# Kernel optimization log

Hardware: AMD Instinct MI355X
Metric: run time of the kernel (lower is better)

Reference implementation:

```python
import jax, jax.numpy as jnp
from jax import lax
import numpy as np

D_MODEL = 1024
BATCH = 8
SEQ = 2048
DEPTH = 2
DEC_BATCH = 128
DEC_SEQ = 1
PAST_LEN = 16384

N_EVEN = (DEPTH + 1) // 2
N_ODD = DEPTH // 2
CONV_CH = D_MODEL // 2
CONV_K = 31
DN_HEAD_DIM = 128
DN_HEADS = (D_MODEL // 2) // DN_HEAD_DIM
DN_WIDTH = DN_HEADS * DN_HEAD_DIM
QKV_CH = 3 * DN_WIDTH
SC_K = 4
DN_CHUNK = 64
EVEN_IN = 3 * CONV_CH + QKV_CH + DN_WIDTH + 2 * DN_HEADS
EVEN_MIX = CONV_CH + DN_WIDTH
EVEN_SPLITS = (CONV_CH, 2 * CONV_CH, 3 * CONV_CH, 3 * CONV_CH + QKV_CH,
               3 * CONV_CH + QKV_CH + DN_WIDTH, 3 * CONV_CH + QKV_CH + DN_WIDTH + DN_HEADS)
POOL_WINDOWS = (2, 4, 8, 16)
POOL_WIDTH = D_MODEL
POOL_GROUP = POOL_WIDTH // len(POOL_WINDOWS)
POOL_BUF = max(POOL_WINDOWS) - 1
N_MEM = 256
XA_HEADS = 4
XA_HEAD_DIM = D_MODEL // XA_HEADS
XA_WIDTH = XA_HEADS * XA_HEAD_DIM
EPS = 1e-6


def rms_norm(x, g):
    xf = x.astype(jnp.float32)
    y = xf * lax.rsqrt(jnp.mean(xf * xf, axis=-1, keepdims=True) + EPS)
    return y.astype(x.dtype) * g.astype(x.dtype)


def layer_norm(x, g, b):
    xf = x.astype(jnp.float32)
    xc = xf - jnp.mean(xf, axis=-1, keepdims=True)
    y = xc * lax.rsqrt(jnp.mean(xc * xc, axis=-1, keepdims=True) + EPS)
    return y.astype(x.dtype) * g.astype(x.dtype) + b.astype(x.dtype)


def l2_normalize(x):
    return x * lax.rsqrt(jnp.sum(x * x, axis=-1, keepdims=True) + EPS)


def causal_depthwise_conv(x, buf, w):
    k_len, ch = w.shape
    xp = jnp.concatenate([buf.astype(x.dtype), x], axis=1)
    y = lax.conv_general_dilated(xp, w.astype(x.dtype)[:, None, :], window_strides=(1,), padding='VALID',
                                 dimension_numbers=('NWC', 'WIO', 'NWC'), feature_group_count=ch)
    return y, xp[:, xp.shape[1] - (k_len - 1):]


def gated_delta_chunked(q, k, v, g, beta, s0):
    b, t, h, dk = q.shape
    dv = v.shape[-1]
    c = DN_CHUNK
    n = t // c

    def blocks(a):
        return jnp.moveaxis(a.reshape((b, n, c, h) + a.shape[3:]), 3, 1)

    q, k, v, g, beta = blocks(q * dk ** -0.5), blocks(k), blocks(v), blocks(g), blocks(beta)
    gc = jnp.cumsum(g, axis=-1)
    incl = jnp.tril(jnp.ones((c, c), dtype=bool))
    strict = jnp.tril(jnp.ones((c, c), dtype=bool), -1)
    diff = gc[..., :, None] - gc[..., None, :]
    decay = jnp.where(incl, jnp.exp(jnp.where(incl, diff, 0.0)), 0.0)
    kb = k * beta[..., None]
    a_low = jnp.where(strict, jnp.einsum('bhnid,bhnjd->bhnij', kb, k) * decay, 0.0)
    rhs = jnp.concatenate([v * beta[..., None], kb * jnp.exp(gc)[..., None]], axis=-1)
    sol = lax.linalg.triangular_solve(a_low + jnp.eye(c, dtype=a_low.dtype), rhs, left_side=True,
                                      lower=True, unit_diagonal=True)
    u, w = sol[..., :dv], sol[..., dv:]
    qk = jnp.where(incl, jnp.einsum('bhnid,bhnjd->bhnij', q, k) * decay, 0.0)
    q_dec = q * jnp.exp(gc)[..., None]
    k_dec = k * jnp.exp(gc[..., -1:] - gc)[..., None]
    g_last = jnp.exp(gc[..., -1])

    def step(s, xs):
        u_n, w_n, qd_n, kd_n, qk_n, gl_n = xs
        v_new = u_n - jnp.einsum('bhcd,bhde->bhce', w_n, s)
        o_n = jnp.einsum('bhcd,bhde->bhce', qd_n, s) + jnp.einsum('bhcj,bhje->bhce', qk_n, v_new)
        s = s * gl_n[..., None, None] + jnp.einsum('bhcd,bhce->bhde', kd_n, v_new)
        return s, o_n

    xs = tuple(jnp.moveaxis(a, 2, 0) for a in (u, w, q_dec, k_dec, qk, g_last))
    s_fin, o = lax.scan(step, s0, xs)
    o = jnp.transpose(o, (1, 0, 3, 2, 4)).reshape(b, t, h, dv)
    return o, s_fin


def gated_delta_recurrent(q, k, v, g, beta, s0):
    q = q * q.shape[-1] ** -0.5

    def step(s, xs):
        q_t, k_t, v_t, g_t, b_t = xs
        s = s * jnp.exp(g_t)[..., None, None]
        v_new = (v_t - jnp.einsum('bhd,bhde->bhe', k_t, s)) * b_t[..., None]
        s = s + jnp.einsum('bhd,bhe->bhde', k_t, v_new)
        return s, jnp.einsum('bhd,bhde->bhe', q_t, s)

    xs = tuple(jnp.moveaxis(a, 1, 0) for a in (q, k, v, g, beta))
    s_fin, o = lax.scan(step, s0, xs)
    return jnp.moveaxis(o, 0, 1), s_fin


def even_mixer(h, conv_buf, qkv_buf, s0, w_in, dw_w, dw_b, ln_g, ln_b, sc_w, a_log, dt_bias, dn_g, w_out,
               recurrent):
    b, t, _ = h.shape
    p = h @ w_in
    glu_val, glu_gate, gate_a, qkv, z, beta_l, a_l = jnp.split(p, EVEN_SPLITS, axis=-1)
    c, conv_buf_new = causal_depthwise_conv(glu_val * jax.nn.sigmoid(glu_gate), conv_buf, dw_w)
    c = jax.nn.silu(layer_norm(c + dw_b.astype(c.dtype), ln_g, ln_b))
    a_out = c * jax.nn.silu(gate_a)
    qkv_c, qkv_buf_new = causal_depthwise_conv(qkv, qkv_buf, sc_w)
    qkv_c = jax.nn.silu(qkv_c).astype(jnp.float32).reshape(b, t, 3, DN_HEADS, DN_HEAD_DIM)
    q = l2_normalize(qkv_c[:, :, 0])
    k = l2_normalize(qkv_c[:, :, 1])
    v = qkv_c[:, :, 2]
    beta = jax.nn.sigmoid(beta_l.astype(jnp.float32))
    g = -jnp.exp(a_log.astype(jnp.float32)) * jax.nn.softplus(a_l.astype(jnp.float32) + dt_bias.astype(jnp.float32))
    delta = gated_delta_recurrent if recurrent else gated_delta_chunked
    o, s_new = delta(q, k, v, g, beta, s0.astype(jnp.float32))
    o = rms_norm(o, dn_g) * jax.nn.silu(z.astype(jnp.float32).reshape(b, t, DN_HEADS, DN_HEAD_DIM))
    b_out = o.reshape(b, t, DN_WIDTH).astype(h.dtype)
    y = jnp.concatenate([a_out, b_out], axis=-1) @ w_out
    return y, conv_buf_new, qkv_buf_new, s_new.astype(s0.dtype)


def causal_multiscale_pool(u, buf, start_pos):
    b, t, ch = u.shape
    up = jnp.concatenate([buf.astype(u.dtype), u], axis=1)
    cs = jnp.cumsum(up.astype(jnp.float32), axis=1)
    cs = jnp.concatenate([jnp.zeros((b, 1, ch), jnp.float32), cs], axis=1)
    pos = start_pos + jnp.arange(t)
    end = cs[:, POOL_BUF + 1:POOL_BUF + 1 + t]
    means = []
    for gi, win in enumerate(POOL_WINDOWS):
        sl = slice(gi * POOL_GROUP, (gi + 1) * POOL_GROUP)
        begin = cs[:, POOL_BUF + 1 - win:POOL_BUF + 1 - win + t, sl]
        cnt = jnp.minimum(pos + 1, win).astype(jnp.float32)
        means.append((end[..., sl] - begin) / cnt[None, :, None])
    pooled = jnp.concatenate(means, axis=-1) - u.astype(jnp.float32)
    return pooled.astype(u.dtype), up[:, up.shape[1] - POOL_BUF:]


def odd_mixer(h, pool_buf, w_in, w_pool, b_pool, scale, w_out, start_pos):
    b, t, _ = h.shape
    u, gate = jnp.split(h @ w_in, 2, axis=-1)
    pooled, buf_new = causal_multiscale_pool(u, pool_buf, start_pos)
    z = jnp.einsum('btgc,gcd->btgd', pooled.reshape(b, t, len(POOL_WINDOWS), POOL_GROUP), w_pool) + b_pool
    z = z.reshape(b, t, POOL_WIDTH) * scale * jax.nn.silu(gate)
    return z @ w_out, buf_new


def memory_cross_attention(h, mk, mv, wq, wo):
    b, t, _ = h.shape
    q = (h @ wq).reshape(b, t, XA_HEADS, XA_HEAD_DIM)
    s = jnp.einsum('bthd,bmhd->bhtm', q, mk.astype(q.dtype)).astype(jnp.float32) * XA_HEAD_DIM ** -0.5
    pr = jax.nn.softmax(s, axis=-1).astype(q.dtype)
    o = jnp.einsum('bhtm,bmhd->bthd', pr, mv.astype(q.dtype)).reshape(b, t, XA_WIDTH)
    return o @ wo


def trunk(x, conv_bufs, qkv_bufs, dn_states, pool_bufs, mem_k, mem_v, prm, start_pos, recurrent):
    new_conv, new_qkv, new_dn, new_pool = [], [], [], []
    for l in range(DEPTH):
        h = rms_norm(x, prm['norm_mix'][l])
        if l % 2 == 0:
            e = l // 2
            y, cb, qb, st = even_mixer(h, conv_bufs[e], qkv_bufs[e], dn_states[e], prm['w_in_even'][e],
                                       prm['dw_w'][e], prm['dw_b'][e], prm['ln_a_g'][e], prm['ln_a_b'][e],
                                       prm['sc_w'][e], prm['a_log'][e], prm['dt_bias'][e],
                                       prm['dn_norm_g'][e], prm['w_out_even'][e], recurrent)
            new_conv.append(cb)
            new_qkv.append(qb)
            new_dn.append(st)
        else:
            o = l // 2
            y, pb = odd_mixer(h, pool_bufs[o], prm['w_in_odd'][o], prm['w_pool'][o], prm['b_pool'][o],
                              prm['pool_scale'][o], prm['w_out_odd'][o], start_pos)
            new_pool.append(pb)
        x = x + y
        h = rms_norm(x, prm['norm_xattn'][l])
        x = x + memory_cross_attention(h, mem_k[l], mem_v[l], prm['w_xq'][l], prm['w_xo'][l])
    y = rms_norm(x, prm['norm_final'])
    return y, jnp.stack(new_conv), jnp.stack(new_qkv), jnp.stack(new_dn), jnp.stack(new_pool)


def setup_inputs(seed: int = 0) -> dict:
    key = jax.random.key(seed)
    ks = jax.random.split(key, 40)

    def nrm(k, shape, scale):
        return jax.random.normal(k, shape, jnp.float32) * scale

    dt = jnp.exp(jax.random.uniform(ks[20], (N_EVEN, DN_HEADS), jnp.float32, np.log(1e-3), np.log(1e-1)))
    return {
        'x_prompt': nrm(ks[0], (BATCH, SEQ, D_MODEL), 1.0),
        'x_sample': nrm(ks[1], (DEC_BATCH, DEC_SEQ, D_MODEL), 1.0),
        'state_conv_a': nrm(ks[2], (N_EVEN, DEC_BATCH, CONV_K - 1, CONV_CH), 0.5),
        'state_qkv_conv': nrm(ks[3], (N_EVEN, DEC_BATCH, SC_K - 1, QKV_CH), 1.0),
        'state_delta': nrm(ks[4], (N_EVEN, DEC_BATCH, DN_HEADS, DN_HEAD_DIM, DN_HEAD_DIM), 0.1),
        'state_pool': nrm(ks[5], (N_ODD, DEC_BATCH, POOL_BUF, POOL_WIDTH), 1.0),
        'cache_mem_k': nrm(ks[6], (DEPTH, DEC_BATCH, N_MEM, XA_HEADS, XA_HEAD_DIM), 1.0),
        'cache_mem_v': nrm(ks[7], (DEPTH, DEC_BATCH, N_MEM, XA_HEADS, XA_HEAD_DIM), 1.0),
        'mem_prompt': nrm(ks[8], (BATCH, N_MEM, D_MODEL), 1.0),
        'norm_mix': 1.0 + nrm(ks[9], (DEPTH, D_MODEL), 0.02),
# ... rest of the reference not shown
```

## Files before the change

kernel.hip:

```cpp
#include <hip/hip_runtime.h>
#include <hip/hip_cooperative_groups.h>
#include <cstdio>
namespace cg = cooperative_groups;

#define DI __device__ __forceinline__
typedef unsigned short bfr;
using bf16x8 = __attribute__((ext_vector_type(8))) short;
using f32x16 = __attribute__((ext_vector_type(16))) float;
typedef __bf16 bf2_t __attribute__((ext_vector_type(2)));
typedef float fl2_t __attribute__((ext_vector_type(2)));
typedef unsigned u32x4 __attribute__((ext_vector_type(4)));
#define MFMA32(a, b, c) __builtin_amdgcn_mfma_f32_32x32x16_bf16((a), (b), (c), 0, 0, 0)

constexpr int NROW = 16512;
constexpr int NPR = 16384;
constexpr int DM = 1024;
constexpr int EIN = 3592, EINP = 3584;
constexpr float EPSF = 1e-6f;

constexpr size_t O_Y = 0;
constexpr size_t O_CONVP = 16777216 + 131072;
constexpr size_t O_QKVP = O_CONVP + 122880;
constexpr size_t O_DELTAP = O_QKVP + 36864;
constexpr size_t O_POOLP = O_DELTAP + 524288;
// ... 5 lines not shown
constexpr size_t O_POOLS = O_DELTAS + 8388608;

struct Params {
  const float *x_prompt, *x_sample, *state_conv_a, *state_qkv_conv, *state_delta, *state_pool, *cache_k, *cache_v, *mem_prompt;
  const float *norm_mix, *norm_xattn, *norm_final, *w_in_even, *w_out_even, *dw_w, *dw_b, *ln_a_g, *ln_a_b, *sc_w, *a_log,
      *dt_bias, *dn_norm_g, *w_in_odd, *w_pool, *b_pool, *pool_scale, *w_out_odd, *w_xq, *w_xk, *w_xv, *w_xo;
  float* out;
  float *X, *QKV, *BGR, *BG, *CONV, *ODN, *U, *GL, *SS;
  bfr *H, *PB, *MIX, *ACT2, *ACT3, *KB, *VT, *MPB;
  bfr *WtInE, *WtOutE, *WtInO, *WtPool, *WtOutO, *WtXq, *WtXk, *WtXv, *WtXo;
  uint4 *WN, *QD, *KD, *QKF;
  unsigned* bar;
  int phase_lo, phase_hi;
};

DI unsigned pack2(float a, float b) {
  fl2_t f = {a, b};
  bf2_t r = __builtin_convertvector(f, bf2_t);
  return __builtin_bit_cast(unsigned, r);
}
DI bfr f2bf(float a) { return (bfr)(pack2(a, 0.f) & 0xffffu); }
DI float bf2f(bfr u) { return __uint_as_float(((unsigned)u) << 16); }
DI float bflo(unsigned u) { return __uint_as_float(u << 16); }
DI float bfhi(unsigned u) { return __uint_as_float(u & 0xffff0000u); }
DI float sigmoidf_(float x) { return 1.0f / (1.0f + __expf(-x)); }
DI float siluf_(float x) { return x / (1.0f + __expf(-x)); }
#define DPPF(v, ctrl, rmask) __builtin_bit_cast(float, __builtin_amdgcn_update_dpp(0, __builtin_bit_cast(int, (v)), (ctrl), (rmask), 0xf, false))
DI float row16_sum(float v) {
  v += DPPF(v, 0xB1, 0xf);
  v += DPPF(v, 0x4E, 0xf);
// ... 79 lines not shown
      const unsigned tg = og / nx;
      if (og + 1u == (tg + 1u) * nx) xb_add(&bar[XB_TOPGEN], 1u);
      else XB_SPIN(xb_ld(&bar[XB_TOPGEN]) == tg, bar);
      __builtin_amdgcn_fence(__ATOMIC_ACQUIRE, "agent");
      xb_add(&bar[XB_XGEN(b.x)], 1u);
      asm volatile("s_waitcnt vmcnt(0)" ::: "memory");
    } else {
      XB_SPIN(xb_ld(&bar[XB_XGEN(b.x)]) == gen, bar);
      __builtin_amdgcn_fence(__ATOMIC_ACQUIRE, "agent");
      asm volatile("s_waitcnt vmcnt(0)" ::: "memory");
    }
  }
  __syncthreads();
}

DI void gemm_mainloop(const bfr* __restrict__ A, int lda, const bfr* __restrict__ Bt, int ldb, int K, int m0, int n0, char* smem, f32x16 (&acc)[2][2]) {
  bfr* As = (bfr*)smem;
  bfr* Bs = As + 128 * 72;
  const int tid = threadIdx.x, lane = tid & 63, wid = tid >> 6, wr = wid >> 1, wc = wid & 1;
  const int r = lane & 31, hl = lane >> 5;
#pragma unroll
  for (int i = 0; i < 2; ++i)
#pragma unroll
    for (int j = 0; j < 2; ++j)
#pragma unroll
      for (int q = 0; q < 16; ++q) acc[i][j][q] = 0.f;
  u32x4 ra[4], rb[4];
  const int nk = K >> 6;
  const bfr* Ab = A + (size_t)m0 * lda;
  const bfr* Bb = Bt + (size_t)n0 * ldb;
#pragma unroll
  for (int i = 0; i < 4; ++i) {
    int chunk = tid + i * 256, row = chunk >> 3, c8 = chunk & 7;
    ra[i] = *(const u32x4*)(Ab + (size_t)row * lda + c8 * 8);
    rb[i] = *(const u32x4*)(Bb + (size_t)row * ldb + c8 * 8);
  }
  for (int kt = 0; kt < nk; ++kt) {
    __syncthreads();
#pragma unroll
    for (int i = 0; i < 4; ++i) {
      int chunk = tid + i * 256, row = chunk >> 3, c8 = chunk & 7;
      *(u32x4*)(As + row * 72 + c8 * 8) = ra[i];
      *(u32x4*)(Bs + row * 72 + c8 * 8) = rb[i];
    }
    __syncthreads();
    if (kt + 1 < nk) {
#pragma unroll
      for (int i = 0; i < 4; ++i) {
        int chunk = tid + i * 256, row = chunk >> 3, c8 = chunk & 7;
        ra[i] = *(const u32x4*)(Ab + (size_t)row * lda + (kt + 1) * 64 + c8 * 8);
        rb[i] = *(const u32x4*)(Bb + (size_t)row * ldb + (kt + 1) * 64 + c8 * 8);
      }
    }
#pragma unroll
    for (int ks = 0; ks < 4; ++ks) {
      bf16x8 af[2], bfg[2];
#pragma unroll
      for (int i = 0; i < 2; ++i) {
        af[i] = *(const bf16x8*)(As + (wr * 64 + i * 32 + r) * 72 + ks * 16 + hl * 8);
        bfg[i] = *(const bf16x8*)(Bs + (wc * 64 + i * 32 + r) * 72 + ks * 16 + hl * 8);
      }
#pragma unroll
      for (int i = 0; i < 2; ++i)
#pragma unroll
        for (int j = 0; j < 2; ++j) acc[i][j] = MFMA32(af[i], bfg[j], acc[i][j]);
    }
  }
}

template <class Epi>
DI void gemm_tile(const bfr* __restrict__ A, int lda, const bfr* __restrict__ Bt, int ldb, int K, int m0, int n0, char* smem, Epi epi) {
  f32x16 acc[2][2];
  gemm_mainloop(A, lda, Bt, ldb, K, m0, n0, smem, acc);
  const int lane = threadIdx.x & 63, wid = threadIdx.x >> 6, wr = wid >> 1, wc = wid & 1, r = lane & 31, hl = lane >> 5;
#pragma unroll
  for (int i = 0; i < 2; ++i)
#pragma unroll
    for (int j = 0; j < 2; ++j)
#pragma unroll
      for (int q = 0; q < 16; ++q) {
        int row = m0 + wr * 64 + i * 32 + crow(q, hl);
        int col = n0 + wc * 64 + j * 32 + r;
        epi(row, col, acc[i][j][q]);
      }
  __syncthreads();
}
template <class Epi, class RowF>
DI void gemm_tile_rs(const bfr* __restrict__ A, int lda, const bfr* __restrict__ Bt, int ldb, int K, int m0, int n0, char* smem, Epi epi, RowF rowf) {
  f32x16 acc[2][2];
  gemm_mainloop(A, lda, Bt, ldb, K, m0, n0, smem, acc);
  const int lane = threadIdx.x & 63, wid = threadIdx.x >> 6, wr = wid >> 1, wc = wid & 1, r = lane & 31, hl = lane >> 5;
#pragma unroll
  for (int i = 0; i < 2; ++i)
#pragma unroll
    for (int q = 0; q < 16; ++q) {
      int row = m0 + wr * 64 + i * 32 + crow(q, hl);
      float rs = 0.f;
#pragma unroll
      for (int j = 0; j < 2; ++j) {
        int col = n0 + wc * 64 + j * 32 + r;
        float v = epi(row, col, acc[i][j][q]);
        rs += v * v;
      }
      rs += __shfl_xor(rs, 16);
      rs += __shfl_xor(rs, 8);
      rs += __shfl_xor(rs, 4);
      rs += __shfl_xor(rs, 2);
      rs += __shfl_xor(rs, 1);
      if (r == 0) rowf(row, rs);
    }
  __syncthreads();
}

template <bool RS, class Epi, class RowF>
DI void gemm_sample(const bfr* __restrict__ A, int lda, const bfr* __restrict__ Bt, int ldb, int K, int N, char* smem, Epi epi, RowF rowf) {
  const int tid = threadIdx.x, lane = tid & 63, wid = tid >> 6, r = lane & 31, hl = lane >> 5;
  float* red = (float*)smem;
  const int nun = 4 * (N >> 5);
  for (int u = blockIdx.x; u < nun; u += gridDim.x) {
    const int mu = u & 3, nu = u >> 2;
    const int kq = K >> 2, k0 = wid * kq;
    const bfr* ap = A + (size_t)(NPR + mu * 32 + r) * lda + k0 + hl * 8;
    const bfr* bp = Bt + (size_t)(nu * 32 + r) * ldb + k0 + hl * 8;
    f32x16 acc;
#pragma unroll
    for (int q = 0; q < 16; ++q) acc[q] = 0.f;
    if (K == 1024) {
#pragma unroll
      for (int ks = 0; ks < 16; ++ks) {
        bf16x8 af = *(const bf16x8*)(ap + ks * 16);
        bf16x8 bf = *(const bf16x8*)(bp + ks * 16);
        acc = MFMA32(af, bf, acc);
      }
    } else {
      for (int ks = 0; ks < (kq >> 4); ++ks) {
        bf16x8 af = *(const bf16x8*)(ap + ks * 16);
        bf16x8 bf = *(const bf16x8*)(bp + ks * 16);
        acc = MFMA32(af, bf, acc);
      }
    }
#pragma unroll
    for (int q = 0; q < 16; ++q) red[(wid * 16 + q) * 64 + lane] = acc[q];
    __syncthreads();
#pragma unroll
    for (int e = 0; e < 4; ++e) {
      const int q = wid + e * 4;
      const float v = red[q * 64 + lane] + red[(16 + q) * 64 + lane] + red[(32 + q) * 64 + lane] + red[(48 + q) * 64 + lane];
      const int row = NPR + mu * 32 + crow(q, hl), col = nu * 32 + r;
      float x = epi(row, col, v);
      if (RS) {
        float s2 = half32_sum_hi(x * x);
        if (r == 31) rowf(row, s2);
      }
    }
    __syncthreads();
  }
}

DI void transpose_tile(const float* __restrict__ W, int ldw, bfr* __restrict__ Wt, int ldt, int k0, int n0, float* sm, int nvalid = 1 << 30) {
  const int tid = threadIdx.x;
#pragma unroll
  for (int i = 0; i < 16; ++i) {
    int idx = tid + i * 256, kk = idx >> 6, nn = idx & 63;
    sm[kk * 65 + nn] = (n0 + nn < nvalid) ? W[(size_t)(k0 + kk) * ldw + n0 + nn] : 0.f;
  }
  __syncthreads();
#pragma unroll
  for (int i = 0; i < 8; ++i) {
    int idx = tid + i * 256, nn = idx >> 5, kp = idx & 31;
    float a = sm[(2 * kp) * 65 + nn], b = sm[(2 * kp + 1) * 65 + nn];
    *(unsigned*)(Wt + (size_t)(n0 + nn) * ldt + k0 + 2 * kp) = pack2(a, b);
  }
  __syncthreads();
}

DI void phase_prep(const Params& p, char* smem) {
  float* sm = (float*)smem;
  for (int tt = blockIdx.x; tt < 4032 + 32; tt += gridDim.x) {
    int t = tt - 32;
    if (tt < 928) {
      int kt = tt / 58, nt = tt % 58;
      transpose_tile(p.w_in_even, EIN, p.WtInE, 1024, kt * 64, nt * 64, sm, EIN);
    } else if (t < 1152) {
      int u = t - 896;
      transpose_tile(p.w_out_even, 1024, p.WtOutE, 1024, (u >> 4) * 64, (u & 15) * 64, sm);
    } else if (t < 1664) {
      int u = t - 1152;
      transpose_tile(p.w_in_odd, 2048, p.WtInO, 1024, (u >> 5) * 64, (u & 31) * 64, sm);
    } else if (t < 1728) {
      int u = t - 1664, g = u >> 4, v = u & 15;
      transpose_tile(p.w_pool + (size_t)g * 65536, 256, p.WtPool + (size_t)g * 65536, 256, (v >> 2) * 64, (v & 3) * 64, sm);
    } else if (t < 1984) {
      int u = t - 1728;
      transpose_tile(p.w_out_odd, 1024, p.WtOutO, 1024, (u >> 4) * 64, (u & 15) * 64, sm);
    } else {
      int u = t - 1984, m = u >> 8, v = u & 255;
      int which = m >> 1, l = m & 1;
      const float* src = (which == 0 ? p.w_xq : which == 1 ? p.w_xk : which == 2 ? p.w_xv : p.w_xo) + (size_t)l * 1048576;
      bfr* dst = (which == 0 ? p.WtXq : which == 1 ? p.WtXk : which == 2 ? p.WtXv : p.WtXo) + (size_t)l * 1048576;
      transpose_tile(src, 1024, dst, 1024, (v >> 4) * 64, (v & 15) * 64, sm);
    }
  }
  {
    for (int i = blockIdx.x * 256 + threadIdx.x; i < 4 * NROW; i += gridDim.x * 256) p.SS[i] = 0.f;
    const int n4 = 2048 * 1024 / 4;
    for (int i = blockIdx.x * 256 + threadIdx.x; i < n4; i += gridDim.x * 256) {
      float4 v = ((const float4*)p.mem_prompt)[i];
      uint2 o;
      o.x = pack2(v.x, v.y);
      o.y = pack2(v.z, v.w);
      ((uint2*)p.MPB)[i] = o;
    }
  }
  {
    const int lane = threadIdx.x & 63, wid = threadIdx.x >> 6;
    float* wT = (float*)smem;
    for (int i = threadIdx.x; i < 2048; i += 256) {
      const int k = i >> 1, hf = i & 1;
      float4 w = *(const float4*)(p.w_in_even + (size_t)k * EIN + EINP + hf * 4);
      wT[(hf * 4 + 0) * 1024 + k] = w.x; wT[(hf * 4 + 1) * 1024 + k] = w.y;
      wT[(hf * 4 + 2) * 1024 + k] = w.z; wT[(hf * 4 + 3) * 1024 + k] = w.w;
    }
    __syncthreads();
    for (int row = blockIdx.x * 4 + wid; row < NROW; row += gridDim.x * 4) {
      const float* xr = row < NPR ? p.x_prompt + (size_t)row * DM : p.x_sample + (size_t)(row - NPR) * DM;
      float4 v[4];
      float ss = 0.f;
#pragma unroll
      for (int j = 0; j < 4; ++j) {
        v[j] = ((const float4*)xr)[j * 64 + lane];
        ss += v[j].x * v[j].x + v[j].y * v[j].y + v[j].z * v[j].z + v[j].w * v[j].w;
      }
// ... 53 lines not shown
}

DI void phase_final_norm(const Params& p) {
  const float* ss = p.SS + 3 * NROW;
  for (int i = blockIdx.x * 256 + threadIdx.x; i < NROW * 256; i += gridDim.x * 256) {
    const int row = i >> 8, c4 = i & 255;
    float4 v = ((const float4*)p.X)[i];
    float4 g = ((const float4*)p.norm_final)[c4];
    const float inv = rsqrtf(ss[row] * (1.0f / 1024.0f) + EPSF);
    float4 o = {v.x * inv * g.x, v.y * inv * g.y, v.z * inv * g.z, v.w * inv * g.w};
    ((float4*)(p.out + O_Y))[i] = o;
  }
}

DI void phase_gemm_in_even(const Params& p, char* smem) {
  const int NT1 = 128 * 28, NT2 = 4 * 128;
  {
    bfr* PB = p.PB;
    gemm_sample<false>(p.H, 1024, p.WtInE, 1024, 1024, EINP, smem,
                       [=](int row, int col, float v) -> float { PB[(size_t)row * EINP + col] = f2bf(v); return 0.f; },
                       [=](int, float) {});
  }
  for (int t = blockIdx.x; t < NT1 + NT2; t += gridDim.x) {
    if (t < NT1) {
      int mt = t / 28, nt = t % 28;
      bfr* PB = p.PB;
      gemm_tile(p.H, 1024, p.WtInE, 1024, 1024, mt * 128, nt * 128, smem,
                [=](int row, int col, float v) { PB[(size_t)row * EINP + col] = f2bf(v); });
    } else {
      int u = t - NT1, gsel = u >> 7, v = u & 127, mt = v >> 3, nt = v & 7;
      int isv = gsel >> 1, l = gsel & 1;
      if (!isv) {
        float* o = p.out + O_MEMK + (size_t)l * 2097152;
        bfr* kb = p.KB + (size_t)l * 2097152;
        gemm_tile(p.MPB, 1024, p.WtXk + (size_t)l * 1048576, 1024, 1024, mt * 128, nt * 128, smem,
                  [=](int row, int col, float v) {
                    o[(size_t)row * 1024 + col] = v;
                    kb[(size_t)row * 1024 + col] = f2bf(v);
                  });
      } else {
        float* o = p.out + O_MEMV + (size_t)l * 2097152;
        bfr* vt = p.VT + (size_t)l * 2097152;
        gemm_tile(p.MPB, 1024, p.WtXv + (size_t)l * 1048576, 1024, 1024, mt * 128, nt * 128, smem,
                  [=](int row, int col, float v) {
                    o[(size_t)row * 1024 + col] = v;
                    int b = row >> 8, mem = row & 255, h = col >> 8, dim = col & 255;
                    int ks = mem >> 4, ml = mem & 15, hl2 = (ml >> 2) & 1, j = ((ml >> 3) << 2) | (ml & 3);
                    int dt = dim >> 5, rr = dim & 31;
                    size_t off = ((((size_t)(b * 4 + h) * 8 + dt) * 16 + ks) * 64 + hl2 * 32 + rr) * 8 + j;
                    vt[off] = f2bf(v);
                  });
      }
    }
  }
}

template <bool IS_P, bool EDGE>
DI void qkv_token(const Params& p, int row, int lane) {
  const int t = row & 2047, b = row >> 11, s = row - NPR;
#pragma unroll 6
  for (int grp = 0; grp < 12; ++grp) {
    const int ch = grp * 128 + lane * 2;
    float x0[4], x1[4];
    if (IS_P) {
      unsigned u[4];
// ... 46 lines not shown
  }
  if (lane < 4) {
    float bl = p.BGR[(size_t)row * 8 + lane], al = p.BGR[(size_t)row * 8 + 4 + lane];
    float beta = sigmoidf_(bl);
    float xx = al + p.dt_bias[lane];
    float sp = xx > 20.f ? xx : log1pf(__expf(xx));
    float g = -__expf(p.a_log[lane]) * sp;
    p.BG[(size_t)row * 8 + lane] = beta;
    p.BG[(size_t)row * 8 + 4 + lane] = g;
  }
}

template <int G0>
DI void qkv_run4_half(const Params& p, int row0, int lane) {
  const int t0 = row0 & 2047, b = row0 >> 11;
  unsigned u[6][7];
  float2 w[6][4];
#pragma unroll
  for (int i = 0; i < 7; ++i) {
    const int rr = (i >= 3 || t0 > 0) ? (row0 - 3 + i) : row0;
    const bfr* rp = p.PB + (size_t)rr * EINP + 1536 + G0 * 128 + lane * 2;
#pragma unroll
    for (int g = 0; g < 6; ++g) u[g][i] = *(const unsigned*)(rp + g * 128);
  }
#pragma unroll
  for (int j = 0; j < 4; ++j) {
    const float* wp = p.sc_w + (size_t)j * 1536 + G0 * 128 + lane * 2;
#pragma unroll
    for (int g = 0; g < 6; ++g) w[g][j] = *(const float2*)(wp + g * 128);
  }
  const float hm = (t0 > 0) ? 1.f : 0.f;
#pragma unroll
  for (int k = 0; k < 4; ++k) {
    const int row = row0 + k;
#pragma unroll
    for (int g = 0; g < 6; ++g) {
      const int grp = G0 + g;
      const int ch = grp * 128 + lane * 2;
      float a0 = 0.f, a1 = 0.f;
#pragma unroll
      for (int j = 0; j < 4; ++j) {
        const int i = k + j;
        const float m = (i >= 3) ? 1.f : hm;
        a0 += w[g][j].x * (bflo(u[g][i]) * m);
        a1 += w[g][j].y * (bfhi(u[g][i]) * m);
      }
      float y0 = siluf_(a0), y1 = siluf_(a1);
      if (grp < 8) {
        float ss = wave_sum(y0 * y0 + y1 * y1);
        float inv = rsqrtf(ss + EPSF);
        if (grp < 4) inv *= 0.08838834764831845f;
        y0 *= inv; y1 *= inv;
      }
      float2 o = {y0, y1};
      *(float2*)(p.QKV + (size_t)row * 1536 + ch) = o;
      if (t0 == 2044 && k >= 1) {
        float2 c = {bflo(u[g][k + 3]), bfhi(u[g][k + 3])};
        *(float2*)(p.out + O_QKVP + ((size_t)b * 3 + (k - 1)) * 1536 + ch) = c;
      }
    }
  }
}
DI void qkv_run4(const Params& p, int row0, int lane) {
  qkv_run4_half<0>(p, row0, lane);
  qkv_run4_half<6>(p, row0, lane);
  if (lane < 16) {
    const int row = row0 + (lane >> 2), hd = lane & 3;
    float bl = p.BGR[(size_t)row * 8 + hd], al = p.BGR[(size_t)row * 8 + 4 + hd];
    float beta = sigmoidf_(bl);
    float xx = al + p.dt_bias[hd];
    float sp = xx > 20.f ? xx : log1pf(__expf(xx));
    float g = -__expf(p.a_log[hd]) * sp;
    p.BG[(size_t)row * 8 + hd] = beta;
    p.BG[(size_t)row * 8 + 4 + hd] = g;
  }
}

DI void conv_a_prompt_item(const Params& p, int item, float* sm) {
  const int half = item & 1, tile = (item >> 1) & 63, b = item >> 7;
  const int tid = threadIdx.x, c = half * 256 + tid, t0 = tile * 32;
// ... 448 lines not shown
      for (int hh = 0; hh < 4; ++hh) {
        const int ch = hh * 128 + lane * 2;
        float ss = wave_sum(o[k][hh].x * o[k][hh].x + o[k][hh].y * o[k][hh].y);
        float inv = rsqrtf(ss * (1.0f / 128.0f) + EPSF);
        float y0 = o[k][hh].x * inv * g.x * siluf_(bflo(zu[k][hh]));
        float y1 = o[k][hh].y * inv * g.y * siluf_(bfhi(zu[k][hh]));
        if (k == 0 || has1) *(unsigned*)(p.MIX + (size_t)rows[k] * 1024 + 512 + ch) = pack2(y0, y1);
      }
  }
}

template <bool FIRST, bool HAS_H>
DI void phase_gemm_resid(const Params& p, const bfr* A, const bfr* Wt, const float* gnext, float* ss, char* smem) {
  float* X = p.X;
  bfr* Hn = p.H;
  const int lane = threadIdx.x & 63, wid = threadIdx.x >> 6, wr = wid >> 1, wc = wid & 1, r = lane & 31, hl = lane >> 5;
  {
    const float* xs = p.x_sample - (size_t)NPR * 1024;
    gemm_sample<true>(A, 1024, Wt, 1024, 1024, 1024, smem,
                      [=](int row, int col, float v) -> float {
                        const size_t o = (size_t)row * 1024 + col;
                        const float xn = (FIRST ? xs[o] : X[o]) + v;
                        X[o] = xn;
                        if (HAS_H) Hn[o] = f2bf(xn * gnext[col]);
                        return xn;
                      },
                      [=](int row, float s2) { unsafeAtomicAdd(ss + row, s2); });
  }
  for (int t = blockIdx.x; t < 128 * 8; t += gridDim.x) {
    const int mt = t >> 3, nt = t & 7, m0 = mt * 128, n0 = nt * 128;
    f32x16 acc[2][2];
    gemm_mainloop(A, 1024, Wt, 1024, 1024, m0, n0, smem, acc);
    const float* xsrc = FIRST ? ((m0 < NPR) ? p.x_prompt : p.x_sample - (size_t)NPR * 1024) : X;
    const int rbase = m0 + wr * 64 + 4 * hl, cbase = n0 + wc * 64 + r;
    float g0 = 0.f, g1 = 0.f;
    if (HAS_H) { g0 = gnext[cbase]; g1 = gnext[cbase + 32]; }
#pragma unroll
    for (int i = 0; i < 2; ++i) {
      float xo[2][16];
#pragma unroll
      for (int j = 0; j < 2; ++j)
#pragma unroll
        for (int q = 0; q < 16; ++q)
          xo[j][q] = xsrc[(size_t)(rbase + i * 32 + crow(q, 0)) * 1024 + cbase + j * 32];
      float rs[16];
#pragma unroll
      for (int q = 0; q < 16; ++q) {
        const size_t o = (size_t)(rbase + i * 32 + crow(q, 0)) * 1024 + cbase;
        const float x0 = xo[0][q] + acc[i][0][q], x1 = xo[1][q] + acc[i][1][q];
        X[o] = x0;
        X[o + 32] = x1;
        if (HAS_H) { Hn[o] = f2bf(x0 * g0); Hn[o + 32] = f2bf(x1 * g1); }
        rs[q] = x0 * x0 + x1 * x1;
      }
#pragma unroll
      for (int q = 0; q < 16; ++q) rs[q] = half32_sum_hi(rs[q]);
      if (r == 31) {
#pragma unroll
        for (int q = 0; q < 16; ++q) unsafeAtomicAdd(ss + rbase + i * 32 + crow(q, 0), rs[q]);
      }
    }
    __syncthreads();
  }
}
DI void phase_gemm_bf16out(const Params& p, const bfr* A, const bfr* Wt, bfr* C, int N, const float* ss, char* smem) {
  const int ntn = N >> 7;
  gemm_sample<false>(A, 1024, Wt, 1024, 1024, N, smem,
                     [=](int row, int col, float v) -> float {
                       float inv = rsqrtf(ss[row] * (1.0f / 1024.0f) + EPSF);
                       C[(size_t)row * N + col] = f2bf(v * inv);
                       return 0.f;
                     },
                     [=](int, float) {});
  for (int t = blockIdx.x; t < 128 * ntn; t += gridDim.x) {
    int mt = t / ntn, nt = t % ntn;
    gemm_tile(A, 1024, Wt, 1024, 1024, mt * 128, nt * 128, smem,
              [=](int row, int col, float v) {
                float inv = rsqrtf(ss[row] * (1.0f / 1024.0f) + EPSF);
                C[(size_t)row * N + col] = f2bf(v * inv);
              });
  }
}

DI void attn_prompt_wave(const Params& p, int l, int b, int hh, int tt, bfr* Obuf) {
  const int lane = threadIdx.x & 63, r = lane & 31, hl = lane >> 5;
  const size_t row0 = (size_t)b * 2048 + tt * 32;
  const bfr* Qp = p.ACT2 + (row0 + r) * 1024 + hh * 256 + hl * 8;
  const bfr* Kp = p.KB + (size_t)l * 2097152 + ((size_t)b * 256 + r) * 1024 + hh * 256 + hl * 8;
  f32x16 st[8];
#pragma unroll
  for (int m = 0; m < 8; ++m)
// ... 192 lines not shown
DI void phase_gemm_pool(const Params& p, char* smem) {
  const bfr* P2 = p.PB;
  bfr* Z = p.ACT3;
  for (int g = 0; g < 4; ++g) {
    const float* bp = p.b_pool + g * 256;
    const float* sc = p.pool_scale + g * 256;
    gemm_sample<false>(p.MIX + g * 256, 1024, p.WtPool + (size_t)g * 65536, 256, 256, 256, smem,
                       [=](int row, int col, float v) -> float {
                         float gate = bf2f(P2[(size_t)row * 2048 + 1024 + g * 256 + col]);
                         float z = (v + bp[col]) * sc[col] * siluf_(gate);
                         Z[(size_t)row * 1024 + g * 256 + col] = f2bf(z);
                         return 0.f;
                       },
                       [=](int, float) {});
  }
  for (int t = blockIdx.x; t < 128 * 8; t += gridDim.x) {
    int mt = t >> 3, g = (t >> 1) & 3, nt = t & 1;
    const float* bp = p.b_pool + g * 256;
    const float* sc = p.pool_scale + g * 256;
    gemm_tile(p.MIX + g * 256, 1024, p.WtPool + (size_t)g * 65536, 256, 256, mt * 128, nt * 128, smem,
              [=](int row, int col, float v) {
                float gate = bf2f(P2[(size_t)row * 2048 + 1024 + g * 256 + col]);
                float z = (v + bp[col]) * sc[col] * siluf_(gate);
                Z[(size_t)row * 1024 + g * 256 + col] = f2bf(z);
              });
  }
}

#ifndef ONLY_PHASE
#define ONLY_PHASE -1
#endif
#define PON(n) (ONLY_PHASE < 0 || ONLY_PHASE == (n))
__global__ void __launch_bounds__(256, 2) mega(Params p) {
  __shared__ __attribute__((aligned(16))) char smem[65536];
  cg::grid_group grid = cg::this_grid();
  if (p.phase_lo < -1000) grid.sync();
  volatile LAS unsigned* xst = (volatile LAS unsigned*)(smem + 65520);
  if (threadIdx.x < 4) xst[threadIdx.x] = 0u;
  __syncthreads();
  XcdBarrier xb = xcd_barrier_post(p.bar, xst);
#ifndef DUPMASK
#define DUPMASK 0
#endif
#define RUN(n, call) do { if (PON(n) && p.phase_lo <= (n) && (n) <= p.phase_hi) { call; if ((DUPMASK >> (n)) & 1) { xcd_barrier(xb); call; } } if (p.phase_lo <= (n) && (n) < p.phase_hi) xcd_barrier(xb); } while (0)
  RUN(0, phase_prep(p, smem));
  RUN(1, phase_gemm_in_even(p, smem));
  RUN(2, phase_even_pointwise(p, smem));
  RUN(3, phase_chunk_prep(p, smem));
  RUN(4, phase_scan(p, smem));
  RUN(5, phase_delta_post(p));
  RUN(6, (phase_gemm_resid<true, true>(p, p.MIX, p.WtOutE, p.norm_xattn, p.SS, smem)));
  RUN(8, phase_gemm_bf16out(p, p.H, p.WtXq, p.ACT2, 1024, p.SS, smem));
  RUN(9, phase_attn(p, 0, smem));
  RUN(10, (phase_gemm_resid<false, true>(p, p.ACT3, p.WtXo, p.norm_mix + 1024, p.SS + NROW, smem)));
  RUN(12, phase_gemm_bf16out(p, p.H, p.WtInO, p.PB, 2048, p.SS + NROW, smem));
  RUN(13, phase_pool(p));
  RUN(14, phase_gemm_pool(p, smem));
  RUN(15, (phase_gemm_resid<false, true>(p, p.ACT3, p.WtOutO, p.norm_xattn + 1024, p.SS + 2 * NROW, smem)));
  RUN(17, phase_gemm_bf16out(p, p.H, p.WtXq + 1048576, p.ACT2, 1024, p.SS + 2 * NROW, smem));
// ... 67 lines not shown
```

Baseline: 1.745 ms.

## Widen GEMM tiles to 128x256 with k-blocked weight layout and double-buffered LDS

The prompt GEMM tiles grow from 128x128 to 128x256 with a BK of 32, and the shared memory is double-buffered so only one barrier runs per k-step. Transposed weights are stored in a k-blocked [K/32][N][32] layout so B-tile loads are contiguous, and the sample GEMM indexing is updated to match. Each A tile is loaded once per 64 k-columns and split across two stages. Opaque threadIdx tricks are meant to cut register pressure, and the qkv conv loop is regrouped into three passes. The larger accumulator (2x4 MFMA tiles) raises register use and halves the tile count per phase, which may hurt load balance.

```diff
diff --git a/kernel.hip b/kernel.hip
--- a/kernel.hip
+++ b/kernel.hip
@@ -43,6 +43,7 @@
   int phase_lo, phase_hi;
 };
 
+DI int opaque_tid() { int t = threadIdx.x; asm volatile("" : "+v"(t)); return t; }
 DI unsigned pack2(float a, float b) {
   fl2_t f = {a, b};
   bf2_t r = __builtin_convertvector(f, bf2_t);
@@ -152,102 +153,83 @@
   __syncthreads();
 }
 
-DI void gemm_mainloop(const bfr* __restrict__ A, int lda, const bfr* __restrict__ Bt, int ldb, int K, int m0, int n0, char* smem, f32x16 (&acc)[2][2]) {
-  bfr* As = (bfr*)smem;
-  bfr* Bs = As + 128 * 72;
-  const int tid = threadIdx.x, lane = tid & 63, wid = tid >> 6, wr = wid >> 1, wc = wid & 1;
+constexpr int GSTAGE = (128 + 256) * 40;
+template <int lda>
+DI void gemm_mainloop(const bfr* __restrict__ A, const bfr* __restrict__ Bt, int NB, int K, int m0, int n0, char* smem, f32x16 (&acc)[2][4]) {
+  bfr* S0 = (bfr*)smem;
+  int tid = threadIdx.x;
+  asm volatile("" : "+v"(tid));
+  const int lane = tid & 63, wid = tid >> 6, wr = wid >> 1, wc = wid & 1;
   const int r = lane & 31, hl = lane >> 5;
 #pragma unroll
   for (int i = 0; i < 2; ++i)
 #pragma unroll
-    for (int j = 0; j < 2; ++j)
+    for (int j = 0; j < 4; ++j)
 #pragma unroll
       for (int q = 0; q < 16; ++q) acc[i][j][q] = 0.f;
   u32x4 ra[4], rb[4];
-  const int nk = K >> 6;
-  const bfr* Ab = A + (size_t)m0 * lda;
-  const bfr* Bb = Bt + (size_t)n0 * ldb;
-#pragma unroll
-  for (int i = 0; i < 4; ++i) {
-    int chunk = tid + i * 256, row = chunk >> 3, c8 = chunk & 7;
-    ra[i] = *(const u32x4*)(Ab + (size_t)row * lda + c8 * 8);
-    rb[i] = *(const u32x4*)(Bb + (size_t)row * ldb + c8 * 8);
-  }
+  const int nk = K >> 5;
+  const int arow = tid >> 3, ac8 = tid & 7, apar = ac8 >> 2;
+  const bfr* Ab = A + (m0 + arow) * lda + ac8 * 8;
+  const int asoff = arow * 40 + (ac8 & 3) * 8;
+  const int brow = tid >> 2, bc4 = tid & 3;
+  const bfr* Bb = Bt + (n0 + brow) * 32 + bc4 * 8;
+  const int bsoff = brow * 40 + bc4 * 8;
+#define GA_LOAD(pr_) do { _Pragma("unroll") for (int i = 0; i < 4; ++i) ra[i] = *(const u32x4*)(Ab + (i * 32) * lda + (pr_) * 64); } while (0)
+#define GB_LOAD(kt_) do { const bfr* bk_ = Bb + (kt_) * NB * 32; \
+    _Pragma("unroll") for (int i = 0; i < 4; ++i) rb[i] = *(const u32x4*)(bk_ + (i * 64) * 32); } while (0)
+#define G_STORE(kt_) do { bfr* as_ = S0 + ((kt_) & 1) * GSTAGE; bfr* bs_ = as_ + 128 * 40; \
+    if (apar == ((kt_) & 1)) { _Pragma("unroll") for (int i = 0; i < 4; ++i) *(u32x4*)(as_ + asoff + i * 32 * 40) = ra[i]; } \
+    _Pragma("unroll") for (int i = 0; i < 4; ++i) *(u32x4*)(bs_ + bsoff + i * 64 * 40) = rb[i]; } while (0)
+  GA_LOAD(0);
+  GB_LOAD(0);
+  G_STORE(0);
+  GB_LOAD(1);
+  __syncthreads();
   for (int kt = 0; kt < nk; ++kt) {
+    if (kt + 1 < nk) G_STORE(kt + 1);
+    if (kt + 2 < nk) {
+      GB_LOAD(kt + 2);
+      if ((kt & 1) == 0) GA_LOAD((kt >> 1) + 1);
+    }
+    const bfr* As = S0 + (kt & 1) * GSTAGE;
+    const bfr* Bs = As + 128 * 40;
+#pragma unroll
+    for (int ks = 0; ks < 2; ++ks) {
+      bf16x8 af[2], bfg[4];
+#pragma unroll
+      for (int i = 0; i < 2; ++i) af[i] = *(const bf16x8*)(As + (wr * 64 + i * 32 + r) * 40 + ks * 16 + hl * 8);
+#pragma unroll
+      for (int j = 0; j < 4; ++j) bfg[j] = *(const bf16x8*)(Bs + (wc * 128 + j * 32 + r) * 40 + ks * 16 + hl * 8);
+#pragma unroll
+      for (int i = 0; i < 2; ++i)
+#pragma unroll
+        for (int j = 0; j < 4; ++j) acc[i][j] = MFMA32(af[i], bfg[j], acc[i][j]);
+    }
     __syncthreads();
-#pragma unroll
-    for (int i = 0; i < 4; ++i) {
-      int chunk = tid + i * 256, row = chunk >> 3, c8 = chunk & 7;
-      *(u32x4*)(As + row * 72 + c8 * 8) = ra[i];
-      *(u32x4*)(Bs + row * 72 + c8 * 8) = rb[i];
-    }
-    __syncthreads();
-    if (kt + 1 < nk) {
-#pragma unroll
-      for (int i = 0; i < 4; ++i) {
-        int chunk = tid + i * 256, row = chunk >> 3, c8 = chunk & 7;
-        ra[i] = *(const u32x4*)(Ab + (size_t)row * lda + (kt + 1) * 64 + c8 * 8);
-        rb[i] = *(const u32x4*)(Bb + (size_t)row * ldb + (kt + 1) * 64 + c8 * 8);
-      }
-    }
-#pragma unroll
-    for (int ks = 0; ks < 4; ++ks) {
-      bf16x8 af[2], bfg[2];
-#pragma unroll
-      for (int i = 0; i < 2; ++i) {
-        af[i] = *(const bf16x8*)(As + (wr * 64 + i * 32 + r) * 72 + ks * 16 + hl * 8);
-        bfg[i] = *(const bf16x8*)(Bs + (wc * 64 + i * 32 + r) * 72 + ks * 16 + hl * 8);
-      }
-#pragma unroll
-      for (int i = 0; i < 2; ++i)
-#pragma unroll
-        for (int j = 0; j < 2; ++j) acc[i][j] = MFMA32(af[i], bfg[j], acc[i][j]);
-    }
-  }
-}
-
-template <class Epi>
-DI void gemm_tile(const bfr* __restrict__ A, int lda, const bfr* __restrict__ Bt, int ldb, int K, int m0, int n0, char* smem, Epi epi) {
-  f32x16 acc[2][2];
-  gemm_mainloop(A, lda, Bt, ldb, K, m0, n0, smem, acc);
-  const int lane = threadIdx.x & 63, wid = threadIdx.x >> 6, wr = wid >> 1, wc = wid & 1, r = lane & 31, hl = lane >> 5;
+  }
+#undef GA_LOAD
+#undef GB_LOAD
+#undef G_STORE
+}
+
+template <int lda, class Epi>
+DI void gemm_tile(const bfr* __restrict__ A, const bfr* __restrict__ Bt, int NB, int K, int m0, int n0, char* smem, Epi epi) {
+  f32x16 acc[2][4];
+  gemm_mainloop<lda>(A, Bt, NB, K, m0, n0, smem, acc);
+  int tid3 = threadIdx.x;
+  asm volatile("" : "+v"(tid3));
+  const int lane = tid3 & 63, wid = tid3 >> 6, wr = wid >> 1, wc = wid & 1, r = lane & 31, hl = lane >> 5;
 #pragma unroll
   for (int i = 0; i < 2; ++i)
 #pragma unroll
-    for (int j = 0; j < 2; ++j)
+    for (int j = 0; j < 4; ++j)
 #pragma unroll
       for (int q = 0; q < 16; ++q) {
         int row = m0 + wr * 64 + i * 32 + crow(q, hl);
-        int col = n0 + wc * 64 + j * 32 + r;
+        int col = n0 + wc * 128 + j * 32 + r;
         epi(row, col, acc[i][j][q]);
       }
-  __syncthreads();
-}
-template <class Epi, class RowF>
-DI void gemm_tile_rs(const bfr* __restrict__ A, int lda, const bfr* __restrict__ Bt, int ldb, int K, int m0, int n0, char* smem, Epi epi, RowF rowf) {
-  f32x16 acc[2][2];
-  gemm_mainloop(A, lda, Bt, ldb, K, m0, n0, smem, acc);
-  const int lane = threadIdx.x & 63, wid = threadIdx.x >> 6, wr = wid >> 1, wc = wid & 1, r = lane & 31, hl = lane >> 5;
-#pragma unroll
-  for (int i = 0; i < 2; ++i)
-#pragma unroll
-    for (int q = 0; q < 16; ++q) {
-      int row = m0 + wr * 64 + i * 32 + crow(q, hl);
-      float rs = 0.f;
-#pragma unroll
-      for (int j = 0; j < 2; ++j) {
-        int col = n0 + wc * 64 + j * 32 + r;
-        float v = epi(row, col, acc[i][j][q]);
-        rs += v * v;
-      }
-      rs += __shfl_xor(rs, 16);
-      rs += __shfl_xor(rs, 8);
-      rs += __shfl_xor(rs, 4);
-      rs += __shfl_xor(rs, 2);
-      rs += __shfl_xor(rs, 1);
-      if (r == 0) rowf(row, rs);
-    }
-  __syncthreads();
 }
 
 template <bool RS, class Epi, class RowF>
@@ -259,7 +241,7 @@
     const int mu = u & 3, nu = u >> 2;
     const int kq = K >> 2, k0 = wid * kq;
     const bfr* ap = A + (size_t)(NPR + mu * 32 + r) * lda + k0 + hl * 8;
-    const bfr* bp = Bt + (size_t)(nu * 32 + r) * ldb + k0 + hl * 8;
+    const bfr* bp = Bt + ((size_t)(k0 >> 5) * ldb + nu * 32 + r) * 32 + hl * 8;
     f32x16 acc;
 #pragma unroll
     for (int q = 0; q < 16; ++q) acc[q] = 0.f;
@@ -267,13 +249,13 @@
 #pragma unroll
       for (int ks = 0; ks < 16; ++ks) {
         bf16x8 af = *(const bf16x8*)(ap + ks * 16);
-        bf16x8 bf = *(const bf16x8*)(bp + ks * 16);
+        bf16x8 bf = *(const bf16x8*)(bp + (size_t)(ks >> 1) * ldb * 32 + (ks & 1) * 16);
         acc = MFMA32(af, bf, acc);
       }
     } else {
       for (int ks = 0; ks < (kq >> 4); ++ks) {
         bf16x8 af = *(const bf16x8*)(ap + ks * 16);
-        bf16x8 bf = *(const bf16x8*)(bp + ks * 16);
+        bf16x8 bf = *(const bf16x8*)(bp + (size_t)(ks >> 1) * ldb * 32 + (ks & 1) * 16);
         acc = MFMA32(af, bf, acc);
       }
     }
@@ -295,7 +277,7 @@
   }
 }
 
-DI void transpose_tile(const float* __restrict__ W, int ldw, bfr* __restrict__ Wt, int ldt, int k0, int n0, float* sm, int nvalid = 1 << 30) {
+DI void transpose_tile(const float* __restrict__ W, int ldw, bfr* __restrict__ Wt, int NB, int k0, int n0, float* sm, int nvalid = 1 << 30) {
   const int tid = threadIdx.x;
 #pragma unroll
   for (int i = 0; i < 16; ++i) {
@@ -307,7 +289,7 @@
   for (int i = 0; i < 8; ++i) {
     int idx = tid + i * 256, nn = idx >> 5, kp = idx & 31;
     float a = sm[(2 * kp) * 65 + nn], b = sm[(2 * kp + 1) * 65 + nn];
-    *(unsigned*)(Wt + (size_t)(n0 + nn) * ldt + k0 + 2 * kp) = pack2(a, b);
+    { const int k = k0 + 2 * kp; *(unsigned*)(Wt + ((size_t)(k >> 5) * NB + n0 + nn) * 32 + (k & 31)) = pack2(a, b); }
   }
   __syncthreads();
 }
@@ -318,13 +300,13 @@
     int t = tt - 32;
     if (tt < 928) {
       int kt = tt / 58, nt = tt % 58;
-      transpose_tile(p.w_in_even, EIN, p.WtInE, 1024, kt * 64, nt * 64, sm, EIN);
+      transpose_tile(p.w_in_even, EIN, p.WtInE, 3712, kt * 64, nt * 64, sm, EIN);
     } else if (t < 1152) {
       int u = t - 896;
       transpose_tile(p.w_out_even, 1024, p.WtOutE, 1024, (u >> 4) * 64, (u & 15) * 64, sm);
     } else if (t < 1664) {
       int u = t - 1152;
-      transpose_tile(p.w_in_odd, 2048, p.WtInO, 1024, (u >> 5) * 64, (u & 31) * 64, sm);
+      transpose_tile(p.w_in_odd, 2048, p.WtInO, 2048, (u >> 5) * 64, (u & 31) * 64, sm);
     } else if (t < 1728) {
       int u = t - 1664, g = u >> 4, v = u & 15;
       transpose_tile(p.w_pool + (size_t)g * 65536, 256, p.WtPool + (size_t)g * 65536, 256, (v >> 2) * 64, (v & 3) * 64, sm);
@@ -353,7 +335,7 @@
   {
     const int lane = threadIdx.x & 63, wid = threadIdx.x >> 6;
     float* wT = (float*)smem;
-    for (int i = threadIdx.x; i < 2048; i += 256) {
+    for (int i = opaque_tid(); i < 2048; i += 256) {
       const int k = i >> 1, hf = i & 1;
       float4 w = *(const float4*)(p.w_in_even + (size_t)k * EIN + EINP + hf * 4);
       wT[(hf * 4 + 0) * 1024 + k] = w.x; wT[(hf * 4 + 1) * 1024 + k] = w.y;
@@ -437,26 +419,26 @@
 }
 
 DI void phase_gemm_in_even(const Params& p, char* smem) {
-  const int NT1 = 128 * 28, NT2 = 4 * 128;
+  const int NT1 = 128 * 14, NT2 = 4 * 64;
   {
     bfr* PB = p.PB;
-    gemm_sample<false>(p.H, 1024, p.WtInE, 1024, 1024, EINP, smem,
+    gemm_sample<false>(p.H, 1024, p.WtInE, 3712, 1024, EINP, smem,
                        [=](int row, int col, float v) -> float { PB[(size_t)row * EINP + col] = f2bf(v); return 0.f; },
                        [=](int, float) {});
   }
   for (int t = blockIdx.x; t < NT1 + NT2; t += gridDim.x) {
     if (t < NT1) {
-      int mt = t / 28, nt = t % 28;
+      int mt = t / 14, nt = t % 14;
       bfr* PB = p.PB;
-      gemm_tile(p.H, 1024, p.WtInE, 1024, 1024, mt * 128, nt * 128, smem,
+      gemm_tile<1024>(p.H, p.WtInE, 3712, 1024, mt * 128, nt * 256, smem,
                 [=](int row, int col, float v) { PB[(size_t)row * EINP + col] = f2bf(v); });
     } else {
-      int u = t - NT1, gsel = u >> 7, v = u & 127, mt = v >> 3, nt = v & 7;
+      int u = t - NT1, gsel = u >> 6, v = u & 63, mt = v >> 2, nt = v & 3;
       int isv = gsel >> 1, l = gsel & 1;
       if (!isv) {
         float* o = p.out + O_MEMK + (size_t)l * 2097152;
         bfr* kb = p.KB + (size_t)l * 2097152;
-        gemm_tile(p.MPB, 1024, p.WtXk + (size_t)l * 1048576, 1024, 1024, mt * 128, nt * 128, smem,
+        gemm_tile<1024>(p.MPB, p.WtXk + (size_t)l * 1048576, 1024, 1024, mt * 128, nt * 256, smem,
                   [=](int row, int col, float v) {
                     o[(size_t)row * 1024 + col] = v;
                     kb[(size_t)row * 1024 + col] = f2bf(v);
@@ -464,14 +446,13 @@
       } else {
         float* o = p.out + O_MEMV + (size_t)l * 2097152;
         bfr* vt = p.VT + (size_t)l * 2097152;
-        gemm_tile(p.MPB, 1024, p.WtXv + (size_t)l * 1048576, 1024, 1024, mt * 128, nt * 128, smem,
+        gemm_tile<1024>(p.MPB, p.WtXv + (size_t)l * 1048576, 1024, 1024, mt * 128, nt * 256, smem,
                   [=](int row, int col, float v) {
                     o[(size_t)row * 1024 + col] = v;
-                    int b = row >> 8, mem = row & 255, h = col >> 8, dim = col & 255;
-                    int ks = mem >> 4, ml = mem & 15, hl2 = (ml >> 2) & 1, j = ((ml >> 3) << 2) | (ml & 3);
-                    int dt = dim >> 5, rr = dim & 31;
-                    size_t off = ((((size_t)(b * 4 + h) * 8 + dt) * 16 + ks) * 64 + hl2 * 32 + rr) * 8 + j;
-                    vt[off] = f2bf(v);
+                    const int ml = row & 15;
+                    const int rowpart = (row >> 8) * 262144 + ((row & 255) >> 4) * 512 + ((ml >> 2) & 1) * 256 + (((ml >> 3) << 2) | (ml & 3));
+                    const int colpart = (col >> 8) * 65536 + ((col & 255) >> 5) * 8192 + (col & 31) * 8;
+                    vt[rowpart + colpart] = f2bf(v);
                   });
       }
     }
@@ -548,27 +529,27 @@
 template <int G0>
 DI void qkv_run4_half(const Params& p, int row0, int lane) {
   const int t0 = row0 & 2047, b = row0 >> 11;
-  unsigned u[6][7];
-  float2 w[6][4];
+  unsigned u[4][7];
+  float2 w[4][4];
 #pragma unroll
   for (int i = 0; i < 7; ++i) {
     const int rr = (i >= 3 || t0 > 0) ? (row0 - 3 + i) : row0;
     const bfr* rp = p.PB + (size_t)rr * EINP + 1536 + G0 * 128 + lane * 2;
 #pragma unroll
-    for (int g = 0; g < 6; ++g) u[g][i] = *(const unsigned*)(rp + g * 128);
+    for (int g = 0; g < 4; ++g) u[g][i] = *(const unsigned*)(rp + g * 128);
   }
 #pragma unroll
   for (int j = 0; j < 4; ++j) {
     const float* wp = p.sc_w + (size_t)j * 1536 + G0 * 128 + lane * 2;
 #pragma unroll
-    for (int g = 0; g < 6; ++g) w[g][j] = *(const float2*)(wp + g * 128);
+    for (int g = 0; g < 4; ++g) w[g][j] = *(const float2*)(wp + g * 128);
   }
   const float hm = (t0 > 0) ? 1.f : 0.f;
 #pragma unroll
   for (int k = 0; k < 4; ++k) {
     const int row = row0 + k;
 #pragma unroll
-    for (int g = 0; g < 6; ++g) {
+    for (int g = 0; g < 4; ++g) {
       const int grp = G0 + g;
       const int ch = grp * 128 + lane * 2;
       float a0 = 0.f, a1 = 0.f;
@@ -597,7 +578,8 @@
 }
 DI void qkv_run4(const Params& p, int row0, int lane) {
   qkv_run4_half<0>(p, row0, lane);
-  qkv_run4_half<6>(p, row0, lane);
+  qkv_run4_half<4>(p, row0, lane);
+  qkv_run4_half<8>(p, row0, lane);
   if (lane < 16) {
     const int row = row0 + (lane >> 2), hd = lane & 3;
     float bl = p.BGR[(size_t)row * 8 + hd], al = p.BGR[(size_t)row * 8 + 4 + hd];
@@ -1076,7 +1058,6 @@
 DI void phase_gemm_resid(const Params& p, const bfr* A, const bfr* Wt, const float* gnext, float* ss, char* smem) {
   float* X = p.X;
   bfr* Hn = p.H;
-  const int lane = threadIdx.x & 63, wid = threadIdx.x >> 6, wr = wid >> 1, wc = wid & 1, r = lane & 31, hl = lane >> 5;
   {
     const float* xs = p.x_sample - (size_t)NPR * 1024;
     gemm_sample<true>(A, 1024, Wt, 1024, 1024, 1024, smem,
@@ -1089,45 +1070,56 @@
                       },
                       [=](int row, float s2) { unsafeAtomicAdd(ss + row, s2); });
   }
-  for (int t = blockIdx.x; t < 128 * 8; t += gridDim.x) {
-    const int mt = t >> 3, nt = t & 7, m0 = mt * 128, n0 = nt * 128;
-    f32x16 acc[2][2];
-    gemm_mainloop(A, 1024, Wt, 1024, 1024, m0, n0, smem, acc);
-    const float* xsrc = FIRST ? ((m0 < NPR) ? p.x_prompt : p.x_sample - (size_t)NPR * 1024) : X;
-    const int rbase = m0 + wr * 64 + 4 * hl, cbase = n0 + wc * 64 + r;
-    float g0 = 0.f, g1 = 0.f;
-    if (HAS_H) { g0 = gnext[cbase]; g1 = gnext[cbase + 32]; }
+  for (int t = blockIdx.x; t < 128 * 4; t += gridDim.x) {
+    const int mt = t >> 2, nt = t & 3, m0 = mt * 128, n0 = nt * 256;
+    f32x16 acc[2][4];
+    gemm_mainloop<1024>(A, Wt, 1024, 1024, m0, n0, smem, acc);
+    int tid2 = threadIdx.x;
+    asm volatile("" : "+v"(tid2));
+    const int lane = tid2 & 63, wid = tid2 >> 6, wr = wid >> 1, wc = wid & 1, r = lane & 31, hl = lane >> 5;
+    const float* xsrc = FIRST ? p.x_prompt : X;
+    const int rbase = m0 + wr * 64 + 4 * hl, cbase = n0 + wc * 128 + r;
 #pragma unroll
     for (int i = 0; i < 2; ++i) {
-      float xo[2][16];
-#pragma unroll
-      for (int j = 0; j < 2; ++j)
-#pragma unroll
-        for (int q = 0; q < 16; ++q)
-          xo[j][q] = xsrc[(size_t)(rbase + i * 32 + crow(q, 0)) * 1024 + cbase + j * 32];
-      float rs[16];
-#pragma unroll
-      for (int q = 0; q < 16; ++q) {
-        const size_t o = (size_t)(rbase + i * 32 + crow(q, 0)) * 1024 + cbase;
-        const float x0 = xo[0][q] + acc[i][0][q], x1 = xo[1][q] + acc[i][1][q];
-        X[o] = x0;
-        X[o + 32] = x1;
-        if (HAS_H) { Hn[o] = f2bf(x0 * g0); Hn[o + 32] = f2bf(x1 * g1); }
-        rs[q] = x0 * x0 + x1 * x1;
-      }
-#pragma unroll
-      for (int q = 0; q < 16; ++q) rs[q] = half32_sum_hi(rs[q]);
-      if (r == 31) {
-#pragma unroll
-        for (int q = 0; q < 16; ++q) unsafeAtomicAdd(ss + rbase + i * 32 + crow(q, 0), rs[q]);
-      }
-    }
-    __syncthreads();
+#pragma unroll
+      for (int qh = 0; qh < 2; ++qh) {
+        float rs[8];
+#pragma unroll
+        for (int q = 0; q < 8; ++q) rs[q] = 0.f;
+#pragma unroll
+        for (int jh = 0; jh < 2; ++jh) {
+          float xo[2][8];
+#pragma unroll
+          for (int jj = 0; jj < 2; ++jj)
+#pragma unroll
+            for (int q = 0; q < 8; ++q)
+              xo[jj][q] = xsrc[(rbase + i * 32 + crow(qh * 8 + q, 0)) * 1024 + cbase + (jh * 2 + jj) * 32];
+#pragma unroll
+          for (int q = 0; q < 8; ++q) {
+            const int o = (rbase + i * 32 + crow(qh * 8 + q, 0)) * 1024 + cbase;
+#pragma unroll
+            for (int jj = 0; jj < 2; ++jj) {
+              const int j = jh * 2 + jj;
+              const float xn = xo[jj][q] + acc[i][j][qh * 8 + q];
+              X[o + j * 32] = xn;
+              if (HAS_H) Hn[o + j * 32] = f2bf(xn * gnext[cbase + j * 32]);
+              rs[q] += xn * xn;
+            }
+          }
+        }
+#pragma unroll
+        for (int q = 0; q < 8; ++q) rs[q] = half32_sum_hi(rs[q]);
+        if (r == 31) {
+#pragma unroll
+          for (int q = 0; q < 8; ++q) unsafeAtomicAdd(ss + rbase + i * 32 + crow(qh * 8 + q, 0), rs[q]);
+        }
+      }
+    }
   }
 }
 DI void phase_gemm_bf16out(const Params& p, const bfr* A, const bfr* Wt, bfr* C, int N, const float* ss, char* smem) {
-  const int ntn = N >> 7;
-  gemm_sample<false>(A, 1024, Wt, 1024, 1024, N, smem,
+  const int ntn = N >> 8;
+  gemm_sample<false>(A, 1024, Wt, N, 1024, N, smem,
                      [=](int row, int col, float v) -> float {
                        float inv = rsqrtf(ss[row] * (1.0f / 1024.0f) + EPSF);
                        C[(size_t)row * N + col] = f2bf(v * inv);
@@ -1136,7 +1128,7 @@
                      [=](int, float) {});
   for (int t = blockIdx.x; t < 128 * ntn; t += gridDim.x) {
     int mt = t / ntn, nt = t % ntn;
-    gemm_tile(A, 1024, Wt, 1024, 1024, mt * 128, nt * 128, smem,
+    gemm_tile<1024>(A, Wt, N, 1024, mt * 128, nt * 256, smem,
               [=](int row, int col, float v) {
                 float inv = rsqrtf(ss[row] * (1.0f / 1024.0f) + EPSF);
                 C[(size_t)row * N + col] = f2bf(v * inv);
@@ -1359,11 +1351,11 @@
                        },
                        [=](int, float) {});
   }
-  for (int t = blockIdx.x; t < 128 * 8; t += gridDim.x) {
-    int mt = t >> 3, g = (t >> 1) & 3, nt = t & 1;
+  for (int t = blockIdx.x; t < 128 * 4; t += gridDim.x) {
+    int mt = t >> 2, g = t & 3, nt = 0;
     const float* bp = p.b_pool + g * 256;
     const float* sc = p.pool_scale + g * 256;
-    gemm_tile(p.MIX + g * 256, 1024, p.WtPool + (size_t)g * 65536, 256, 256, mt * 128, nt * 128, smem,
+    gemm_tile<1024>(p.MIX + g * 256, p.WtPool + (size_t)g * 65536, 256, 256, mt * 128, nt * 256, smem,
               [=](int row, int col, float v) {
                 float gate = bf2f(P2[(size_t)row * 2048 + 1024 + g * 256 + col]);
                 float z = (v + bp[col]) * sc[col] * siluf_(gate);
@@ -1383,11 +1375,12 @@
   volatile LAS unsigned* xst = (volatile LAS unsigned*)(smem + 65520);
   if (threadIdx.x < 4) xst[threadIdx.x] = 0u;
   __syncthreads();
-  XcdBarrier xb = xcd_barrier_post(p.bar, xst);
+  (void)xcd_barrier_post(p.bar, xst);
+#define XB_NOW() do { XcdBarrier b_; b_.bar = p.bar; b_.x = xb_xcc_id(); b_.st = (volatile LAS unsigned*)(smem + 65520); xcd_barrier(b_); } while (0)
 #ifndef DUPMASK
 #define DUPMASK 0
 #endif
-#define RUN(n, call) do { if (PON(n) && p.phase_lo <= (n) && (n) <= p.phase_hi) { call; if ((DUPMASK >> (n)) & 1) { xcd_barrier(xb); call; } } if (p.phase_lo <= (n) && (n) < p.phase_hi) xcd_barrier(xb); } while (0)
+#define RUN(n, call) do { if (PON(n) && p.phase_lo <= (n) && (n) <= p.phase_hi) { call; if ((DUPMASK >> (n)) & 1) { XB_NOW(); call; } } if (p.phase_lo <= (n) && (n) < p.phase_hi) XB_NOW(); } while (0)
   RUN(0, phase_prep(p, smem));
   RUN(1, phase_gemm_in_even(p, smem));
   RUN(2, phase_even_pointwise(p, smem));
```

After: 1.694 ms. 2.9% less time.
